# Kernel optimization log

Measured on AMD Instinct MI355X. Metric: run time of the kernel, lower is better.

## Reference

```python
import jax, jax.numpy as jnp
from jax import lax

D_MODEL = 2048
BATCH = 4
SEQ = 8192
DEPTH = 1

GRID_W = 64
CTX_LEN = 256
NH_A = 8
DK_A = 128
DV_A = 256
QK_A = NH_A * DK_A
V_A = NH_A * DV_A
CONV_W = 3
CHUNK = 64
M_INIT = -1e30
NH_B = 16
NKV_B = 4
HD_B = 128
Q_B = NH_B * HD_B
KV_B = NKV_B * HD_B
ROT_HALF = HD_B // 2
ROPE_THETA = 10000.0
Q_BLOCK = 128
EPS = 1e-6
ALPHA = (2 * DEPTH) ** 0.25
BETA = (8 * DEPTH) ** -0.25
KV_WIDTHS = (2 * QK_A, V_A, 4 * NH_A, KV_B, KV_B)
N_KV = 2 * QK_A + V_A + 4 * NH_A + 2 * KV_B
OUT_WIDTHS = (V_A, V_A, Q_B, Q_B, 2 * D_MODEL)
N_IN = N_KV + 2 * V_A + 2 * Q_B + 2 * D_MODEL


def _split(p, widths, start=0):
    outs = []
    off = start
    for w in widths:
        outs.append(p[..., off:off + w])
        off += w
    return outs


def layer_norm(x, w=None, b=None):
    xf = x.astype(jnp.float32)
    mu = xf.mean(-1, keepdims=True)
    var = jnp.mean(jnp.square(xf - mu), -1, keepdims=True)
    y = (xf - mu) * lax.rsqrt(var + EPS)
    if w is not None:
        y = y * w.astype(jnp.float32) + b.astype(jnp.float32)
    return y.astype(x.dtype)


def rms_norm(x, w):
    xf = x.astype(jnp.float32)
    y = xf * lax.rsqrt(jnp.mean(jnp.square(xf), -1, keepdims=True) + EPS)
    return (y * w.astype(jnp.float32)).astype(x.dtype)


def dwconv_centred(x, w, b):
    T = x.shape[1]
    pad = CONV_W // 2
    xp = jnp.pad(x, ((0, 0), (pad, CONV_W - 1 - pad), (0, 0)))
    y = b
    for j in range(CONV_W):
        y = y + xp[:, j:j + T] * w[j]
    return y


def rope_tables(n):
    rows_n = n // GRID_W
    row = jnp.repeat(jnp.arange(rows_n), GRID_W).astype(jnp.float32)
    col = jnp.tile(jnp.arange(GRID_W), rows_n).astype(jnp.float32)
    inv = ROPE_THETA ** (-jnp.arange(0, ROT_HALF, 2, dtype=jnp.float32) / ROT_HALF)
    ang_r = row[:, None] * inv[None]
    ang_c = col[:, None] * inv[None]
    return (jnp.cos(ang_r), jnp.sin(ang_r), jnp.cos(ang_c), jnp.sin(ang_c))


def _rot(xh, cos, sin):
    h = xh.shape[-1] // 2
    x1, x2 = xh[..., :h], xh[..., h:]
    cos = cos[None, :, None, :]
    sin = sin[None, :, None, :]
    return jnp.concatenate([x1 * cos - x2 * sin, x1 * sin + x2 * cos], axis=-1)


def apply_rope_2d(x, rope):
    cr, sr, cc, sc = rope
    xf = x.astype(jnp.float32)
    y = jnp.concatenate([_rot(xf[..., :ROT_HALF], cr, sr),
                         _rot(xf[..., ROT_HALF:], cc, sc)], axis=-1)
    return y.astype(x.dtype)


def zero_state(b):
    return (jnp.zeros((b, NH_A, DV_A, DK_A), jnp.float32),
            jnp.zeros((b, NH_A, DK_A), jnp.float32),
            jnp.full((b, NH_A), M_INIT, jnp.float32))


def mlstm_chunked(q, k, v, log_i, log_f, state):
    B, T, H, _ = q.shape
    nc = T // CHUNK

    def to_chunks(a):
        a = a.reshape((B, nc, CHUNK, H) + a.shape[3:])
        return jnp.moveaxis(a, (1, 3), (0, 2))

    tril = jnp.tril(jnp.ones((CHUNK, CHUNK), bool))

    def step(carry, xs):
        C0, n0, m0 = carry
        qc, kc, vc, ic, fc = xs
        b = jnp.cumsum(fc, axis=-1)
        d = jnp.where(tril, b[..., :, None] - b[..., None, :] + ic[..., None, :], -jnp.inf)
        m_inter = b + m0[..., None]
        m = jnp.maximum(m_inter, d.max(-1))
        w = jnp.exp(d - m[..., None])
        a = jnp.exp(m_inter - m)
        s = jnp.einsum('bhjd,bhsd->bhjs', qc, kc) * w
        num = (a[..., None] * jnp.einsum('bhvd,bhjd->bhjv', C0, qc)
               + jnp.einsum('bhjs,bhsv->bhjv', s, vc))
        den = a * jnp.einsum('bhd,bhjd->bhj', n0, qc) + s.sum(-1)
        h = num / jnp.maximum(jnp.abs(den), jnp.exp(-m))[..., None]
        m_end = m[..., -1]
        w_end = jnp.exp(b[..., -1:] - b + ic - m_end[..., None])
        a_end = a[..., -1]
        C = a_end[..., None, None] * C0 + jnp.einsum('bhs,bhsv,bhsd->bhvd', w_end, vc, kc)
        n = a_end[..., None] * n0 + jnp.einsum('bhs,bhsd->bhd', w_end, kc)
        return (C, n, m_end), h

    xs = tuple(to_chunks(a) for a in (q, k, v, log_i, log_f))
    state, h = lax.scan(step, state, xs)
    h = jnp.moveaxis(h, (0, 2), (1, 3)).reshape(B, T, H, v.shape[-1])
    return h, state


def mlstm_final_state(k, v, log_i, log_f):
    b = jnp.cumsum(log_f, axis=1)
    g = b[:, -1:] - b + log_i
    m = g.max(axis=1)
    w = jnp.exp(g - m[:, None])
    C = jnp.einsum('bth,bthv,bthd->bhvd', w, v, k)
    n = jnp.einsum('bth,bthd->bhd', w, k)
    return (C, n, m)


def _flip(*arrs):
    return [jnp.flip(a, axis=1) for a in arrs]


def mlstm_inputs(qk_pre, v_a, if_a, conv_w, conv_b, b_if):
    B, T = v_a.shape[:2]
    qk = jax.nn.silu(dwconv_centred(qk_pre, conv_w, conv_b)).astype(jnp.float32)
    q = qk[..., :QK_A].reshape(B, T, NH_A, DK_A)
    k = qk[..., QK_A:].reshape(B, T, NH_A, DK_A) * (DK_A ** -0.5)
    v = v_a.astype(jnp.float32).reshape(B, T, NH_A, DV_A)
    gt = (if_a + b_if).astype(jnp.float32).reshape(B, T, 4, NH_A)
    fwd = (gt[:, :, 0], jax.nn.log_sigmoid(gt[:, :, 1]))
    bwd = (gt[:, :, 2], jax.nn.log_sigmoid(gt[:, :, 3]))
    return q, k, v, fwd, bwd


def attn_kv(k_b, v_b, k_norm_w, rope):
    B, T = k_b.shape[:2]
    k = rms_norm(k_b.reshape(B, T, NKV_B, HD_B), k_norm_w)
    if rope is not None:
        k = apply_rope_2d(k, rope)
    return k, v_b.reshape(B, T, NKV_B, HD_B)


def attend_blocks(q, k_all, v_all):
    B, S = q.shape[:2]
    G = NH_B // NKV_B
    nb = S // Q_BLOCK
    qb = q.reshape(B, nb, Q_BLOCK, NKV_B, G, HD_B).transpose(1, 0, 2, 3, 4, 5)
    scale = HD_B ** -0.5

    def one(qblk):
        s = jnp.einsum('bqkgd,btkd->bkgqt', qblk, k_all).astype(jnp.float32) * scale
        p = jax.nn.softmax(s, axis=-1).astype(v_all.dtype)
        return jnp.einsum('bkgqt,btkd->bqkgd', p, v_all)

    o = lax.map(one, qb)
    return o.transpose(1, 0, 2, 3, 4, 5).reshape(B, S, Q_B)


def branch_merge(h_a, o_attn, o_a, z_a, z_b, g_logits, mh_norm_w, w_ba, w_bb, w_out):
    B, T = h_a.shape[:2]
    h = rms_norm(h_a, mh_norm_w.reshape(NH_A, DV_A)).reshape(B, T, V_A)
    y_a = (jax.nn.sigmoid(o_a) * h * jax.nn.silu(z_a)) @ w_ba
    y_b = (o_attn * jax.nn.silu(z_b)) @ w_bb
    g_a, g_b = jnp.split(g_logits, 2, axis=-1)
    return (jax.nn.sigmoid(g_a) * y_a + jax.nn.sigmoid(g_b) * y_b) @ w_out


def trunk_layer(x, ctx, c, c_ctx, rope, w_mod, b_mod, w_in, b_if, conv_w, conv_b,
                mh_norm_w, q_norm_w, k_norm_w, w_ba, w_bb, w_out, ln_w, ln_b, update_ctx):
    B, S = x.shape[:2]
    T_c = ctx.shape[1]
    shift, scale, gate = [m[:, None, :] for m in jnp.split(jax.nn.silu(c) @ w_mod + b_mod, 3, axis=-1)]
    shift_c, scale_c, gate_c = jnp.split(jax.nn.silu(c_ctx) @ w_mod + b_mod, 3, axis=-1)
    u = layer_norm(x) * (1 + scale) + shift
    u_c = layer_norm(ctx) * (1 + scale_c) + shift_c
    p = u @ w_in
    p_c = u_c @ (w_in if update_ctx else w_in[:, :N_KV])

    qk_c, va_c, if_c, kb_c, vb_c = _split(p_c, KV_WIDTHS)
    qc, kc, vc, gf_c, gb_c = mlstm_inputs(qk_c, va_c, if_c, conv_w, conv_b, b_if)
    k_bc, v_bc = attn_kv(kb_c, vb_c, k_norm_w, None)
    if update_ctx:
        h_cf, st_f = mlstm_chunked(qc, kc, vc, *gf_c, zero_state(B))
        h_cb, st_b = mlstm_chunked(*_flip(qc, kc, vc, *gb_c), zero_state(B))
        h_c = (h_cf + jnp.flip(h_cb, axis=1)).astype(ctx.dtype)
        o_ac, z_ac, q_bc, z_bc, g_c = _split(p_c, OUT_WIDTHS, N_KV)
        q_bc = rms_norm(q_bc.reshape(B, T_c, NH_B, HD_B), q_norm_w)
        o_attn_c = attend_blocks(q_bc, k_bc, v_bc)
        out_c = branch_merge(h_c, o_attn_c, o_ac, z_ac, z_bc, g_c, mh_norm_w, w_ba, w_bb, w_out)
        ctx_new = layer_norm(ALPHA * ctx + gate_c * out_c, ln_w, ln_b)
    else:
        st_f = mlstm_final_state(kc, vc, *gf_c)
        st_b = mlstm_final_state(*_flip(kc, vc, *gb_c))
        ctx_new = ctx

    qk_l, va_l, if_l, kb_l, vb_l = _split(p, KV_WIDTHS)
    o_a, z_a, q_b, z_b, g_l = _split(p, OUT_WIDTHS, N_KV)
    ql, kl, vl, gf_l, gb_l = mlstm_inputs(qk_l, va_l, if_l, conv_w, conv_b, b_if)
    h_f, _ = mlstm_chunked(ql, kl, vl, *gf_l, st_f)
    h_b, _ = mlstm_chunked(*_flip(ql, kl, vl, *gb_l), st_b)
    h_l = (h_f + jnp.flip(h_b, axis=1)).astype(x.dtype)

    q_l = apply_rope_2d(rms_norm(q_b.reshape(B, S, NH_B, HD_B), q_norm_w), rope)
    k_bl, v_bl = attn_kv(kb_l, vb_l, k_norm_w, rope)
    k_all = jnp.concatenate([k_bc, k_bl], axis=1)
    v_all = jnp.concatenate([v_bc, v_bl], axis=1)
    o_attn = attend_blocks(q_l, k_all, v_all)

    out = branch_merge(h_l, o_attn, o_a, z_a, z_b, g_l, mh_norm_w, w_ba, w_bb, w_out)
    x_new = layer_norm(ALPHA * x + gate * out, ln_w, ln_b)
    return x_new, ctx_new


def setup_inputs(seed: int = 0) -> dict:
    key = jax.random.key(seed)
    ks = jax.random.split(key, 20)
    D = D_MODEL
    nrm = jax.random.normal
    b_if_i = 0.1 * nrm(ks[8], (DEPTH, 2, 1, NH_A))
    b_if_f = 3.0 + 0.5 * nrm(ks[9], (DEPTH, 2, 1, NH_A))
    b_if = jnp.concatenate([b_if_i, b_if_f], axis=2).reshape(DEPTH, 4 * NH_A)
    return {
# ... rest of the reference not shown
```

## Files before the change

kernel.hip:

```cpp
#include <hip/hip_runtime.h>
#include <hip/hip_cooperative_groups.h>
#include <cstdio>
#include <cstdint>
namespace cg = cooperative_groups;

constexpr int DM = 2048, NB = 4, SEQ = 8192, CTXL = 256;
constexpr int M_TOK = NB * SEQ, M_CTX = NB * CTXL, M_ALL = M_TOK + M_CTX;
constexpr int SKV = CTXL + SEQ;
constexpr int N_IN = 17440, N1P = 17664;
constexpr float LN_EPS = 1e-6f;
constexpr float ALPHA_DN = 1.189207115002721f;
constexpr int LDS_BYTES = 132 * 1024;

constexpr size_t SZ_W2 = (size_t)2048 * 2048 * 2;
constexpr size_t SZ_ALL = (size_t)M_ALL * 2048 * 2;
constexpr size_t SZ_TOK = (size_t)M_TOK * 2048 * 2;
constexpr size_t SZ_KV = (size_t)NB * SKV * 512 * 2;
constexpr size_t OFF_WT_BA = 0, OFF_WT_BB = SZ_W2, OFF_WT_OUT = 2 * SZ_W2;
constexpr size_t OFF_MOD = 3 * SZ_W2;
constexpr size_t OFF_ROPE = OFF_MOD + 131072;
constexpr size_t OFF_U = OFF_ROPE + 32768;
constexpr size_t OFF_QAKA = OFF_U;
constexpr size_t OFF_QKPRE = OFF_U + SZ_ALL;
constexpr size_t OFF_HF = OFF_QKPRE, OFF_MERGED = OFF_QKPRE;
// ... 495 lines not shown
    auto r0 = __builtin_amdgcn_permlane32_swap(a0, b0, false, false); auto r1 = __builtin_amdgcn_permlane32_swap(a1, b1, false, false); \
    u32x4 w = {r0[0], r1[0], r0[1], r1[1]}; OUT = *reinterpret_cast<bf16x8*>(&w); } while (0)
  PK4(p0, 0, pa0); PK4(p0, 8, pa1); PK4(p1, 0, pa2); PK4(p1, 8, pa3);
#undef PK4
}
__device__ __forceinline__ void qkt(f32x16& p0, f32x16& p1, const char* Ks, const bf16x8* qr, int r32, int hi) {
  p0 = f32x16{}; p1 = f32x16{};
  for (int d0 = 0; d0 < 8; ++d0) { int cb = (d0 * 16 + hi * 8) * 2;
    bf16x8 b0 = *reinterpret_cast<const bf16x8*>(Ks + KSWZ(r32, cb));
    bf16x8 b1 = *reinterpret_cast<const bf16x8*>(Ks + KSWZ(32 + r32, cb));
    p0 = __builtin_amdgcn_mfma_f32_32x32x16_bf16(b0, qr[d0], p0, 0, 0, 0);
    p1 = __builtin_amdgcn_mfma_f32_32x32x16_bf16(b1, qr[d0], p1, 0, 0, 0); }
}
__device__ __forceinline__ int v_st(int k, int c) { const int kk = (k & ~0xC) | ((k & 4) << 1) | ((k & 8) >> 1); return ((kk >> 3) * 4 + (c >> 5)) * 512 + ((kk & 7) * 32 + (c & 31)) * 2; }
__device__ __forceinline__ int v_rd_base(int lane) { return ((lane & 3) << 3) | (((lane >> 2) & 3) << 6) | (((lane >> 4) & 1) << 5) | (((lane >> 5) & 1) << 8); }
constexpr int v_rd_off(int d0, int ks, int half) { return d0 * 512 + ks * 4096 + half * 2048; }
template <int OFF> __device__ __forceinline__ s16x4 tr_read(int vb) {
  s16x4 r; asm volatile("ds_read_b64_tr_b16 %0, %1 offset:%2" : "=&v"(r) : "v"(vb), "i"(OFF) : "memory"); return r;
}
#define PKLH(L, H) (bf16x8){L[0], L[1], L[2], L[3], H[0], H[1], H[2], H[3]}
template <int D0> __device__ __forceinline__ void pv_one(f32x16& od, int vb, bf16x8 pa0, bf16x8 pa1, bf16x8 pa2, bf16x8 pa3) {
  const s16x4 l0 = tr_read<v_rd_off(D0, 0, 0)>(vb), h0 = tr_read<v_rd_off(D0, 0, 1)>(vb), l1 = tr_read<v_rd_off(D0, 1, 0)>(vb), h1 = tr_read<v_rd_off(D0, 1, 1)>(vb);
  const s16x4 l2 = tr_read<v_rd_off(D0, 2, 0)>(vb), h2 = tr_read<v_rd_off(D0, 2, 1)>(vb), l3 = tr_read<v_rd_off(D0, 3, 0)>(vb), h3 = tr_read<v_rd_off(D0, 3, 1)>(vb);
  asm volatile("s_waitcnt lgkmcnt(0)" ::: "memory"); SBAR();
  od = __builtin_amdgcn_mfma_f32_32x32x16_bf16(pa0, PKLH(l0, h0), od, 0, 0, 0);
  od = __builtin_amdgcn_mfma_f32_32x32x16_bf16(pa1, PKLH(l1, h1), od, 0, 0, 0);
  od = __builtin_amdgcn_mfma_f32_32x32x16_bf16(pa2, PKLH(l2, h2), od, 0, 0, 0);
  od = __builtin_amdgcn_mfma_f32_32x32x16_bf16(pa3, PKLH(l3, h3), od, 0, 0, 0);
}
__device__ __forceinline__ void pv_d0(f32x16* o, int vb, bf16x8 pa0, bf16x8 pa1, bf16x8 pa2, bf16x8 pa3) {
  pv_one<0>(o[0], vb, pa0, pa1, pa2, pa3); pv_one<1>(o[1], vb, pa0, pa1, pa2, pa3); pv_one<2>(o[2], vb, pa0, pa1, pa2, pa3); pv_one<3>(o[3], vb, pa0, pa1, pa2, pa3);
}
__device__ __forceinline__ void attn_dense_body(bf16_t* __restrict__ Qb, const bf16_t* __restrict__ Kh, const bf16_t* __restrict__ Vh, int seq, char* lds) {
  int tid_l = threadIdx.x; asm volatile("" : "+v"(tid_l)); const int tid = tid_l, wid = tid >> 6, lane = tid & 63, r32 = lane & 31, hi = lane >> 5;
  char* V_lds = lds; char* K_lds = lds + 2 * SHM_V;
  float* wsf = (float*)(lds + 2 * SHM_V + 2 * SHM_K) + wid * 64; float* li_l = wsf; float* al_l = wsf + 32;
  float m_reg = -1e30f, l_reg = 0; f32x16 o[4] = {}; bf16x8 qr[8];
  const bf16_t* Qw = Qb + (long)(wid * QBLK + r32) * LDQ + hi * 8;
#pragma unroll
  for (int d0 = 0; d0 < 8; ++d0) qr[d0] = *reinterpret_cast<const bf16x8*>(Qw + d0 * 16);
  const int sr = tid >> 4, sc = (tid & 15) * 8, vst0 = v_st(sr, sc), vst1 = v_st(32 + sr, sc);
  const int vb0 = (int)(uintptr_t)V_lds + v_rd_base(lane);
  struct { bf16x8 vs0, vs1, ks0, ks1; } sr_[1];
#define SLOAD(i, k0) do { sr_[i].vs0 = *reinterpret_cast<const bf16x8*>(&Vh[(long)((k0) + sr) * LDK + sc]); sr_[i].vs1 = *reinterpret_cast<const bf16x8*>(&Vh[(long)((k0) + 32 + sr) * LDK + sc]); \
    sr_[i].ks0 = *reinterpret_cast<const bf16x8*>(&Kh[(long)((k0) + sr) * LDK + sc]); sr_[i].ks1 = *reinterpret_cast<const bf16x8*>(&Kh[(long)((k0) + 32 + sr) * LDK + sc]); } while (0)
#define SWRITE(b, i) do { *(bf16x8*)(V_lds + (b) * SHM_V + vst0) = sr_[i].vs0;          \
    *(bf16x8*)(V_lds + (b) * SHM_V + vst1) = sr_[i].vs1; int kc = sc * 2;               \
    *(bf16x8*)(K_lds + (b) * SHM_K + KSWZ(sr, kc)) = sr_[i].ks0;                       \
    *(bf16x8*)(K_lds + (b) * SHM_K + KSWZ(32 + sr, kc)) = sr_[i].ks1; } while (0)
#define SWAIT() asm volatile("s_waitcnt vmcnt(0)" ::: "memory")
#define RESC(a) do { if (__any((a) < 1.f)) { if (hi == 0) al_l[r32] = (a); asm volatile("s_waitcnt lgkmcnt(0)" ::: "memory"); \
    for (int d = 0; d < 4; ++d) for (int r = 0; r < 16; ++r) o[d][r] *= al_l[crow(r, hi)]; } } while (0)
  f32x16 pA0, pA1, pB0, pB1; float mnA, mnB, alA, alB; bf16x8 pa0, pa1, pa2, pa3; const int NT = seq / KVBLK;
  constexpr int SE = 0, SO = 0;
  SLOAD(SE, 0); asm volatile("s_waitcnt vmcnt(0)" ::: "memory"); SWRITE(0, SE); __syncthreads();
  qkt(pA0, pA1, K_lds, qr, r32, hi); partialSM(pA0, pA1, m_reg, mnA, alA);
  SLOAD(SO, KVBLK);
  SWAIT(); SWRITE(1, SO); __syncthreads();
  for (int j = 1; j + 1 < NT; j += 2) {
    SBAR(); qkt(pB0, pB1, K_lds + SHM_K, qr, r32, hi);
    finishSM(pA0, pA1, alA, l_reg, pa0, pa1, pa2, pa3); SBAR();
    SLOAD(SO, (j + 1) * KVBLK); SBAR();
    pv_d0(o, vb0, pa0, pa1, pa2, pa3); partialSM(pB0, pB1, m_reg, mnB, alB);
    __syncthreads(); SWAIT(); SWRITE(0, SE);
    RESC(alB); __syncthreads();
    SBAR(); qkt(pA0, pA1, K_lds, qr, r32, hi);
    finishSM(pB0, pB1, alB, l_reg, pa0, pa1, pa2, pa3); SBAR();
    SLOAD(SE, (j + 2) * KVBLK); SBAR();
    pv_d0(o, vb0 + (int)SHM_V, pa0, pa1, pa2, pa3); partialSM(pA0, pA1, m_reg, mnA, alA);
    __syncthreads(); SWAIT(); SWRITE(1, SO);
    RESC(alA); __syncthreads();
  }
  SBAR(); qkt(pB0, pB1, K_lds + SHM_K, qr, r32, hi);
  finishSM(pA0, pA1, alA, l_reg, pa0, pa1, pa2, pa3); SBAR();
  pv_d0(o, vb0, pa0, pa1, pa2, pa3); partialSM(pB0, pB1, m_reg, mnB, alB);
  __syncthreads(); RESC(alB);
  finishSM(pB0, pB1, alB, l_reg, pa0, pa1, pa2, pa3); SBAR();
  pv_d0(o, vb0 + (int)SHM_V, pa0, pa1, pa2, pa3);
  if (hi == 0) li_l[r32] = l_reg; asm volatile("s_waitcnt lgkmcnt(0)" ::: "memory");
  float rli[16];
#pragma unroll
  for (int r = 0; r < 16; ++r) rli[r] = __builtin_amdgcn_rcpf(li_l[crow(r, hi)]);
  bf16_t* qo = Qb + (long)(wid * QBLK + 4 * hi) * LDQ + r32; const bf16_t* zo = qo + (long)((OFF_ZB - OFF_QB) / 2);
#pragma unroll
  for (int r = 0; r < 16; ++r) { const int ro = ((r & 3) + 8 * (r >> 2)) * LDQ;
    const float z0 = bf2f(zo[ro]), z1 = bf2f(zo[ro + 32]), z2 = bf2f(zo[ro + 64]), z3 = bf2f(zo[ro + 96]);
    const float v0 = o[0][r] * rli[r] * z0, v1 = o[1][r] * rli[r] * z1, v2 = o[2][r] * rli[r] * z2, v3 = o[3][r] * rli[r] * z3;
    qo[ro] = (bf16_t)(cvtpk(v0, v0) & 0xffffu); qo[ro + 32] = (bf16_t)(cvtpk(v1, v1) & 0xffffu); qo[ro + 64] = (bf16_t)(cvtpk(v2, v2) & 0xffffu); qo[ro + 96] = (bf16_t)(cvtpk(v3, v3) & 0xffffu);
    asm volatile("" ::: "memory"); }
#undef SLOAD
#undef SWRITE
#undef SWAIT
#undef RESC
}
}

namespace ml {
using att::crow; using att::cvtpk; using att::v_st; using att::v_rd_base; using att::v_rd_off; using att::tr_read;
constexpr int O_QS = 0, O_KS = 17408, O_C0 = 34816, O_KTR = 52224, O_VTR = 68608, O_SP = 84992, O_F = 94208;
constexpr int NCH = 132;
template <int KS> __device__ __forceinline__ bf16x8 trfrag(int vb) {
  const s16x4 l = tr_read<v_rd_off(0, KS, 0)>(vb), h = tr_read<v_rd_off(0, KS, 1)>(vb);
  asm volatile("s_waitcnt lgkmcnt(0)" ::: "memory"); SBAR();
  return PKLH(l, h);
}
__device__ __forceinline__ bf16x8 scale_frag(bf16x8 v, const float* we) {
  const u32x4 w = *reinterpret_cast<const u32x4*>(&v); float f[8]; unpack8(w, f);
  const float4 s0 = *(const float4*)we, s1 = *(const float4*)(we + 4);
  f[0] *= s0.x; f[1] *= s0.y; f[2] *= s0.z; f[3] *= s0.w; f[4] *= s1.x; f[5] *= s1.y; f[6] *= s1.z; f[7] *= s1.w;
  const u32x4 o = pack8(f); return *reinterpret_cast<const bf16x8*>(&o);
}
__device__ __forceinline__ int chunk_row0(int c, int b, bool rev) {
  if (!rev) return c < 4 ? M_TOK + b * CTXL + 64 * c : b * SEQ + 64 * (c - 4);
  return c < 4 ? M_TOK + b * CTXL + 64 * (3 - c) : b * SEQ + 64 * (131 - c);
}
__device__ __forceinline__ void gate_scan(float gi, float gf, float bi, float bfb, float& m0, float* S, int lane, int jn) {
  const float li = gi + bi, xf = gf + bfb; const float lf = fminf(xf, 0.f) - log1pf(__expf(-fabsf(xf)));
  float bb = lf;
#pragma unroll
  for (int o = 1; o < 64; o <<= 1) { const float t = __shfl_up(bb, o); if (lane >= o) bb += t; }
  const float g = li - bb; float cm = g;
#pragma unroll
  for (int o = 1; o < 64; o <<= 1) { const float t = __shfl_up(cm, o); if (lane >= o) cm = fmaxf(cm, t); }
  const float Mx = fmaxf(m0, cm), m = bb + Mx, a = __expf(m0 - Mx), em = __expf(-m);
  const float bL = __shfl(bb, 63), ML = __shfl(Mx, 63), aend = __shfl(a, 63);
  S[jn] = g; S[64 + jn] = Mx; S[128 + jn] = a; S[192 + jn] = em; S[256 + jn] = __expf(g - ML); if (lane == 0) S[320] = aend;
  m0 = bL + ML;
}
__device__ void mlstm_scan(const Params& p, char* lds, int item) {
  int tid_l = threadIdx.x; asm volatile("" : "+v"(tid_l)); const int tid = tid_l, wid = __builtin_amdgcn_readfirstlane(tid >> 6), lane = tid & 63, r32 = lane & 31, hi = lane >> 5;
  const int dir = item & 1, vs = (item >> 1) & 3, bh = item >> 3, b = bh >> 3, h = bh & 7;
  const bool rev = dir != 0, flip = !rev;
  const bf16_t* QK = (const bf16_t*)(p.ws + OFF_QAKA); const bf16_t* VA = (const bf16_t*)(p.ws + OFF_VA); const float* GT = (const float*)(p.ws + OFF_GATES);
  bf16_t* H = (bf16_t*)(p.ws + (rev ? OFF_HB : OFF_HF));
  float* F = (float*)(lds + O_F); float *NQ = F + 768, *RS = F + 832, *N0 = F + 960;
  for (int i = tid; i < 64 * 272 / 4; i += 512) ((unsigned*)(lds + O_C0))[i] = 0u;
  if (tid < 128) N0[tid] = 0.f;
  f32x16 cacc = {}; f32x16 acc1 = {}; float nreg = 0.f, m0 = -1e30f;
  const float bi = p.in[7][dir * 16 + h], bfb = p.in[7][dir * 16 + 8 + h];
  const int qrow0 = tid >> 4, qc = (tid & 15) * 8, vrow = tid >> 3, vc = (tid & 7) * 8;
  const int jnat = 63 - lane, jg = flip ? lane : jnat;
  bf16x8 q0, q1, k0, k1, v0; float gi1 = 0.f, gf1 = 0.f, gi2 = 0.f, gf2 = 0.f;
  u32x2 hw0 = {0u, 0u}, hw1 = {0u, 0u}, hw2 = {0u, 0u}, hw3 = {0u, 0u}; bf16_t* hpend = nullptr;
  { const int R0 = chunk_row0(0, b, rev); const bf16_t* qp = QK + (size_t)(R0 + qrow0) * 2048 + h * 128 + qc;
    q0 = *(const bf16x8*)qp; q1 = *(const bf16x8*)(qp + 32 * 2048); k0 = *(const bf16x8*)(qp + 1024); k1 = *(const bf16x8*)(qp + 1024 + 32 * 2048);
    v0 = *(const bf16x8*)(VA + (size_t)(R0 + vrow) * 2048 + h * 256 + vs * 64 + vc);
    if (wid == 0) { const float g0i = GT[(size_t)(R0 + jg) * 32 + dir * 16 + h], g0f = GT[(size_t)(R0 + jg) * 32 + dir * 16 + 8 + h];
      const int R1 = chunk_row0(1, b, rev); gi1 = GT[(size_t)(R1 + jg) * 32 + dir * 16 + h]; gf1 = GT[(size_t)(R1 + jg) * 32 + dir * 16 + 8 + h];
      gate_scan(g0i, g0f, bi, bfb, m0, F, lane, jnat); } }
  const int w4 = wid & 3, t_hi = w4 >> 1, t_lo = w4 & 1;
  for (int c = 0; c < NCH; ++c) {
    const int R0 = chunk_row0(c, b, rev); const bool isctx = c < 4;
    float* S = F + (c & 1) * 384; float *G = S, *MX = S + 64, *A = S + 128, *EM = S + 192, *WE = S + 256;
    __syncthreads();
    { const int ra = flip ? 63 - qrow0 : qrow0, rb = flip ? 31 - qrow0 : qrow0 + 32, rv = flip ? 63 - vrow : vrow;
    *(bf16x8*)(lds + O_QS + ra * 272 + qc * 2) = q0; *(bf16x8*)(lds + O_QS + rb * 272 + qc * 2) = q1;
    *(bf16x8*)(lds + O_KS + ra * 272 + qc * 2) = k0; *(bf16x8*)(lds + O_KS + rb * 272 + qc * 2) = k1;
    *(bf16x8*)(lds + O_KTR + v_st(ra, qc)) = k0; *(bf16x8*)(lds + O_KTR + v_st(rb, qc)) = k1;
    *(bf16x8*)(lds + O_VTR + v_st(rv, vc)) = v0; }
    if (hpend) { *(u32x2*)(hpend) = hw0; *(u32x2*)(hpend + 8) = hw1; *(u32x2*)(hpend + 16) = hw2; *(u32x2*)(hpend + 24) = hw3; hpend = nullptr; }
    if (c + 1 < NCH) { const int R1 = chunk_row0(c + 1, b, rev); const bf16_t* qp = QK + (size_t)(R1 + qrow0) * 2048 + h * 128 + qc;
      q0 = *(const bf16x8*)qp; q1 = *(const bf16x8*)(qp + 32 * 2048); k0 = *(const bf16x8*)(qp + 1024); k1 = *(const bf16x8*)(qp + 1024 + 32 * 2048);
      v0 = *(const bf16x8*)(VA + (size_t)(R1 + vrow) * 2048 + h * 256 + vs * 64 + vc); }
    if (wid == 0 && c + 2 < NCH) { const int R2 = chunk_row0(c + 2, b, rev); gi2 = GT[(size_t)(R2 + jg) * 32 + dir * 16 + h]; gf2 = GT[(size_t)(R2 + jg) * 32 + dir * 16 + 8 + h]; }
    __syncthreads();
    if (wid < 4) {
      f32x16 pS = {};
      const char* ka = lds + O_KS + (32 * t_hi + r32) * 272 + hi * 16; const char* qb = lds + O_QS + (32 * t_lo + r32) * 272 + hi * 16;
#pragma unroll
      for (int d0 = 0; d0 < 8; ++d0) pS = __builtin_amdgcn_mfma_f32_32x32x16_bf16(*(const bf16x8*)(ka + d0 * 32), *(const bf16x8*)(qb + d0 * 32), pS, 0, 0, 0);
      const int j = 32 * t_lo + r32; const float mxj = MX[j]; float ps = 0.f;
#pragma unroll
      for (int r = 0; r < 16; ++r) { const int s = 32 * t_hi + crow(r, hi); const bool ok = (s >= j);
        const float arg = ok ? (G[s] - mxj) : -1e30f; const float wv = __builtin_amdgcn_exp2f(arg * 1.4426950408889634f); pS[r] *= wv; ps += pS[r]; }
      ps += __shfl_xor(ps, 32); if (hi == 0) RS[t_hi * 64 + j] = ps;
#pragma unroll
      for (int g4 = 0; g4 < 4; ++g4) { u32x2 w; w.x = cvtpk(pS[4 * g4], pS[4 * g4 + 1]); w.y = cvtpk(pS[4 * g4 + 2], pS[4 * g4 + 3]);
        *(u32x2*)(lds + O_SP + j * 144 + (32 * t_hi + 8 * g4 + 4 * hi) * 2) = w; }
    } else {
      acc1 = f32x16{};
      const char* ca = lds + O_C0 + (32 * t_hi + r32) * 272 + hi * 16; const char* qb = lds + O_QS + (32 * t_lo + r32) * 272 + hi * 16;
#pragma unroll
      for (int d0 = 0; d0 < 8; ++d0) acc1 = __builtin_amdgcn_mfma_f32_32x32x16_bf16(*(const bf16x8*)(ca + d0 * 32), *(const bf16x8*)(qb + d0 * 32), acc1, 0, 0, 0);
      const int t4 = tid - 256, jq = t4 >> 2, part = t4 & 3; float sum = 0.f;
      const char* qrow = lds + O_QS + jq * 272 + part * 64;
#pragma unroll
      for (int i = 0; i < 4; ++i) { float f[8]; unpack8(*(const u32x4*)(qrow + 16 * i), f);
#pragma unroll
        for (int e = 0; e < 8; ++e) sum += f[e] * N0[part * 32 + 8 * i + e]; }
      sum += __shfl_xor(sum, 1); sum += __shfl_xor(sum, 2); if (part == 0) NQ[jq] = sum;
    }
    __syncthreads();
    const float aend = S[320];
    if (wid == 0 && c + 1 < NCH) { gate_scan(gi1, gf1, bi, bfb, m0, F + ((c + 1) & 1) * 384, lane, jnat); gi1 = gi2; gf1 = gf2; }
    if (wid >= 4) {
      f32x16 acc2 = {};
      const int vbv = (int)(uintptr_t)(lds + O_VTR) + v_rd_base(lane) + t_hi * 512;
      const char* sb = lds + O_SP + (32 * t_lo + r32) * 144 + hi * 16;
      const s16x4 l0 = tr_read<v_rd_off(0, 0, 0)>(vbv), h0 = tr_read<v_rd_off(0, 0, 1)>(vbv), l1 = tr_read<v_rd_off(0, 1, 0)>(vbv), h1 = tr_read<v_rd_off(0, 1, 1)>(vbv);
      const s16x4 l2 = tr_read<v_rd_off(0, 2, 0)>(vbv), h2 = tr_read<v_rd_off(0, 2, 1)>(vbv), l3 = tr_read<v_rd_off(0, 3, 0)>(vbv), h3 = tr_read<v_rd_off(0, 3, 1)>(vbv);
      const bf16x8 s0 = *(const bf16x8*)(sb), s1 = *(const bf16x8*)(sb + 32), s2 = *(const bf16x8*)(sb + 64), s3 = *(const bf16x8*)(sb + 96);
      asm volatile("s_waitcnt lgkmcnt(0)" ::: "memory"); SBAR();
      acc2 = __builtin_amdgcn_mfma_f32_32x32x16_bf16(PKLH(l0, h0), s0, acc2, 0, 0, 0);
      acc2 = __builtin_amdgcn_mfma_f32_32x32x16_bf16(PKLH(l1, h1), s1, acc2, 0, 0, 0);
      acc2 = __builtin_amdgcn_mfma_f32_32x32x16_bf16(PKLH(l2, h2), s2, acc2, 0, 0, 0);
      acc2 = __builtin_amdgcn_mfma_f32_32x32x16_bf16(PKLH(l3, h3), s3, acc2, 0, 0, 0);
      const int j = 32 * t_lo + r32; const float aj = A[j]; const float den = aj * NQ[j] + RS[j] + RS[64 + j];
      const float inv = 1.0f / fmaxf(fabsf(den), EM[j]);
      if (!isctx) { hpend = H + (size_t)(R0 + (flip ? 63 - j : j)) * 2048 + h * 256 + vs * 64 + 32 * t_hi + 4 * hi;
#define HPK(g4) (u32x2){cvtpk((aj * acc1[4 * g4] + acc2[4 * g4]) * inv, (aj * acc1[4 * g4 + 1] + acc2[4 * g4 + 1]) * inv), cvtpk((aj * acc1[4 * g4 + 2] + acc2[4 * g4 + 2]) * inv, (aj * acc1[4 * g4 + 3] + acc2[4 * g4 + 3]) * inv)}
        hw0 = HPK(0); hw1 = HPK(1); hw2 = HPK(2); hw3 = HPK(3);
#undef HPK
      }
    }
    if (wid == 2 || wid == 3) { const int d = tid - 128; float s = 0.f;
#pragma unroll 8
      for (int si = 0; si < 64; ++si) s += WE[si] * bf2f(*(const bf16_t*)(lds + O_KS + si * 272 + d * 2));
      nreg = aend * nreg + s; N0[d] = nreg; }
    { const int dt = wid & 3, vt2 = wid >> 2;
      const int kb = (int)(uintptr_t)(lds + O_KTR) + v_rd_base(lane) + dt * 512;
      const int vb2 = (int)(uintptr_t)(lds + O_VTR) + v_rd_base(lane) + vt2 * 512;
      const s16x4 kl0 = tr_read<v_rd_off(0, 0, 0)>(kb), kh0 = tr_read<v_rd_off(0, 0, 1)>(kb), kl1 = tr_read<v_rd_off(0, 1, 0)>(kb), kh1 = tr_read<v_rd_off(0, 1, 1)>(kb);
      const s16x4 kl2 = tr_read<v_rd_off(0, 2, 0)>(kb), kh2 = tr_read<v_rd_off(0, 2, 1)>(kb), kl3 = tr_read<v_rd_off(0, 3, 0)>(kb), kh3 = tr_read<v_rd_off(0, 3, 1)>(kb);
      const s16x4 vl0 = tr_read<v_rd_off(0, 0, 0)>(vb2), vh0 = tr_read<v_rd_off(0, 0, 1)>(vb2), vl1 = tr_read<v_rd_off(0, 1, 0)>(vb2), vh1 = tr_read<v_rd_off(0, 1, 1)>(vb2);
      const s16x4 vl2 = tr_read<v_rd_off(0, 2, 0)>(vb2), vh2 = tr_read<v_rd_off(0, 2, 1)>(vb2), vl3 = tr_read<v_rd_off(0, 3, 0)>(vb2), vh3 = tr_read<v_rd_off(0, 3, 1)>(vb2);
      asm volatile("s_waitcnt lgkmcnt(0)" ::: "memory"); SBAR();
#pragma unroll
      for (int r = 0; r < 16; ++r) cacc[r] *= aend;
      cacc = __builtin_amdgcn_mfma_f32_32x32x16_bf16(PKLH(kl0, kh0), scale_frag(PKLH(vl0, vh0), WE + 0 + 8 * hi), cacc, 0, 0, 0);
      cacc = __builtin_amdgcn_mfma_f32_32x32x16_bf16(PKLH(kl1, kh1), scale_frag(PKLH(vl1, vh1), WE + 16 + 8 * hi), cacc, 0, 0, 0);
      cacc = __builtin_amdgcn_mfma_f32_32x32x16_bf16(PKLH(kl2, kh2), scale_frag(PKLH(vl2, vh2), WE + 32 + 8 * hi), cacc, 0, 0, 0);
      cacc = __builtin_amdgcn_mfma_f32_32x32x16_bf16(PKLH(kl3, kh3), scale_frag(PKLH(vl3, vh3), WE + 48 + 8 * hi), cacc, 0, 0, 0);
#pragma unroll
      for (int g4 = 0; g4 < 4; ++g4) { u32x2 w; w.x = cvtpk(cacc[4 * g4], cacc[4 * g4 + 1]); w.y = cvtpk(cacc[4 * g4 + 2], cacc[4 * g4 + 3]);
        *(u32x2*)(lds + O_C0 + (32 * vt2 + r32) * 272 + (32 * dt + 8 * g4 + 4 * hi) * 2) = w; }
    }
  }
  if (hpend) { *(u32x2*)(hpend) = hw0; *(u32x2*)(hpend + 8) = hw1; *(u32x2*)(hpend + 16) = hw2; *(u32x2*)(hpend + 24) = hw3; }
  __syncthreads();
}
}

__device__ void phase4_mixers(const Params& p, char* lds) {
  for (int item = blockIdx.x; item < 256; item += gridDim.x) ml::mlstm_scan(p, lds, item);
  bf16_t* QB = (bf16_t*)(p.ws + OFF_QB);
  const bf16_t* KA = (const bf16_t*)(p.ws + OFF_KALL); const bf16_t* VAl = (const bf16_t*)(p.ws + OFF_VALL);
  for (int i = blockIdx.x; i < 2048; i += gridDim.x) {
    const int g = i >> 7, b = g >> 2, kvh = g & 3, hq = kvh * 4 + ((i >> 5) & 3), qb = i & 31;
    const size_t qoff = (size_t)(b * SEQ + qb * 256) * 2048 + hq * 128, koff = (size_t)b * SKV * 512 + kvh * 128;
    att::attn_dense_body(QB + qoff, KA + koff, VAl + koff, SKV, lds);
    __syncthreads();
  }
}

#define GRID_SYNC() do { asm volatile("s_waitcnt vmcnt(0) lgkmcnt(0)" ::: "memory"); grid.sync(); } while (0)
__global__ void __launch_bounds__(512, 2) fwd_megakernel(Params p) {
  extern __shared__ __attribute__((aligned(16))) unsigned char lds[];
  cg::grid_group grid = cg::this_grid();
  unsigned char* ws = p.ws;
  PG8_LAS unsigned char* lds3 = (PG8_LAS unsigned char*)lds;
  phase0_prep(p, lds);
  GRID_SYNC();
  phase1_ln_mod(p);
  GRID_SYNC();
  { pg8::Gemm g{(const bf16_t*)(ws + OFF_U), (const bf16_t*)(ws + OFF_WT_IN), M_ALL, N1P, 2048}; InProjOrder S; S.init((int)gridDim.x, (int)blockIdx.x);
    Epi1 E{ws, (unsigned char*)p.out}; pg8::gemm_phase<Epi1, InProjOrder>(lds3, g, S, E); }
  GRID_SYNC();
  phase3_elem(p);
  GRID_SYNC();
  phase4_mixers(p, (char*)lds);
  GRID_SYNC();
  phase5_gate(p);
  GRID_SYNC();
  { pg8::Gemm g{(const bf16_t*)(ws + OFF_OZ), (const bf16_t*)(ws + OFF_WT_BA), M_TOK, 2048, 2048}; pg8::StaticOrder S; S.init(M_TOK, 2048, (int)gridDim.x, (int)blockIdx.x);
    Epi2a E{(bf16_t*)(ws + OFF_TMP), (const bf16_t*)p.out}; pg8::gemm_phase<Epi2a, pg8::StaticOrder>(lds3, g, S, E); }
  __syncthreads();
  { pg8::Gemm g{(const bf16_t*)(ws + OFF_QB), (const bf16_t*)(ws + OFF_WT_BB), M_TOK, 2048, 2048}; pg8::StaticOrder S; S.init(M_TOK, 2048, (int)gridDim.x, (int)blockIdx.x);
    Epi2b E{(const bf16_t*)(ws + OFF_TMP), (const bf16_t*)p.out + (size_t)M_TOK * 2048, (bf16_t*)(ws + OFF_MERGED)}; pg8::gemm_phase<Epi2b, pg8::StaticOrder>(lds3, g, S, E); }
  GRID_SYNC();
  { pg8::Gemm g{(const bf16_t*)(ws + OFF_MERGED), (const bf16_t*)(ws + OFF_WT_OUT), M_TOK, 2048, 2048}; pg8::StaticOrder S; S.init(M_TOK, 2048, (int)gridDim.x, (int)blockIdx.x);
    Epi3 E{p.in[0], (const float*)(ws + OFF_MOD), p.out}; pg8::gemm_phase<Epi3, pg8::StaticOrder>(lds3, g, S, E); }
  GRID_SYNC();
  phase8_final_ln(p);
}

extern "C" void kernel_launch(void* const* d_in, const int* in_sizes, int n_in, void* d_out, int out_size, void* d_ws, size_t ws_size, hipStream_t stream) {
  static int grid_blocks = 0;
  if (!grid_blocks) {
    if (n_in != 18 || out_size != M_TOK * DM || ws_size < WS_END) { fprintf(stderr, "kernel_launch: unexpected shapes (n_in %d out %d ws %zu need %zu)\n", n_in, out_size, ws_size, (size_t)WS_END); grid_blocks = -1; return; }
    int dev = 0, cus = 0, per_cu = 0;
    (void)hipGetDevice(&dev);
    (void)hipDeviceGetAttribute(&cus, hipDeviceAttributeMultiprocessorCount, dev);
    (void)hipFuncSetAttribute((const void*)fwd_megakernel, hipFuncAttributeMaxDynamicSharedMemorySize, LDS_BYTES);
    (void)hipOccupancyMaxActiveBlocksPerMultiprocessor(&per_cu, fwd_megakernel, 512, LDS_BYTES);
    if (per_cu < 1) per_cu = 1;
    grid_blocks = cus * per_cu;
  }
  if (grid_blocks < 0) return;
  Params p{};
  for (int i = 0; i < 18; ++i) p.in[i] = (const float*)d_in[i];
  p.out = (float*)d_out; p.ws = (unsigned char*)d_ws;
  void* args[] = {&p};
  hipError_t e = hipLaunchCooperativeKernel((void*)fwd_megakernel, dim3(grid_blocks), dim3(512), args, LDS_BYTES, stream);
  if (e != hipSuccess) fprintf(stderr, "cooperative launch failed: %s (grid %d)\n", hipGetErrorString(e), grid_blocks);
}
```

Baseline: 7.137 ms.

## Widen mLSTM scan items to 128 value columns and co-schedule with attention

Each mLSTM scan work item now covers 128 value columns instead of 64, which halves the item count to 128. All eight waves now do the inter-chunk and intra-chunk MFMAs, and a pre-scaled V copy in LDS replaces the per-fragment gate scaling in the state update. With a 256-block grid, the attention tiles are placed by a fixed schedule so blocks that skip scan work start attention early. The change also swaps log1pf for the fast __logf, batches the z-gate loads in the attention epilogue, and simplifies gate prefetching. In exchange it uses more LDS and registers, and the softplus becomes slightly less accurate.

```diff
diff --git a/kernel.hip b/kernel.hip
--- a/kernel.hip
+++ b/kernel.hip
@@ -601,12 +601,15 @@
 #pragma unroll
   for (int r = 0; r < 16; ++r) rli[r] = __builtin_amdgcn_rcpf(li_l[crow(r, hi)]);
   bf16_t* qo = Qb + (long)(wid * QBLK + 4 * hi) * LDQ + r32; const bf16_t* zo = qo + (long)((OFF_ZB - OFF_QB) / 2);
+  unsigned short zz[64];
 #pragma unroll
   for (int r = 0; r < 16; ++r) { const int ro = ((r & 3) + 8 * (r >> 2)) * LDQ;
-    const float z0 = bf2f(zo[ro]), z1 = bf2f(zo[ro + 32]), z2 = bf2f(zo[ro + 64]), z3 = bf2f(zo[ro + 96]);
-    const float v0 = o[0][r] * rli[r] * z0, v1 = o[1][r] * rli[r] * z1, v2 = o[2][r] * rli[r] * z2, v3 = o[3][r] * rli[r] * z3;
-    qo[ro] = (bf16_t)(cvtpk(v0, v0) & 0xffffu); qo[ro + 32] = (bf16_t)(cvtpk(v1, v1) & 0xffffu); qo[ro + 64] = (bf16_t)(cvtpk(v2, v2) & 0xffffu); qo[ro + 96] = (bf16_t)(cvtpk(v3, v3) & 0xffffu);
-    asm volatile("" ::: "memory"); }
+    zz[4 * r] = zo[ro]; zz[4 * r + 1] = zo[ro + 32]; zz[4 * r + 2] = zo[ro + 64]; zz[4 * r + 3] = zo[ro + 96]; }
+  asm volatile("" ::: "memory");
+#pragma unroll
+  for (int r = 0; r < 16; ++r) { const int ro = ((r & 3) + 8 * (r >> 2)) * LDQ;
+    const float v0 = o[0][r] * rli[r] * bf2f(zz[4 * r]), v1 = o[1][r] * rli[r] * bf2f(zz[4 * r + 1]), v2 = o[2][r] * rli[r] * bf2f(zz[4 * r + 2]), v3 = o[3][r] * rli[r] * bf2f(zz[4 * r + 3]);
+    qo[ro] = (bf16_t)(cvtpk(v0, v0) & 0xffffu); qo[ro + 32] = (bf16_t)(cvtpk(v1, v1) & 0xffffu); qo[ro + 64] = (bf16_t)(cvtpk(v2, v2) & 0xffffu); qo[ro + 96] = (bf16_t)(cvtpk(v3, v3) & 0xffffu); }
 #undef SLOAD
 #undef SWRITE
 #undef SWAIT
@@ -616,7 +619,7 @@
 
 namespace ml {
 using att::crow; using att::cvtpk; using att::v_st; using att::v_rd_base; using att::v_rd_off; using att::tr_read;
-constexpr int O_QS = 0, O_KS = 17408, O_C0 = 34816, O_KTR = 52224, O_VTR = 68608, O_SP = 84992, O_F = 94208;
+constexpr int O_QS = 0, O_KS = 17408, O_C0 = 34816, O_KTR = 69632, O_VTR = 86016, O_VW = 102400, O_SP = 118784, O_F = 128000;
 constexpr int NCH = 132;
 template <int KS> __device__ __forceinline__ bf16x8 trfrag(int vb) {
   const s16x4 l = tr_read<v_rd_off(0, KS, 0)>(vb), h = tr_read<v_rd_off(0, KS, 1)>(vb);
@@ -634,7 +637,7 @@
   return c < 4 ? M_TOK + b * CTXL + 64 * (3 - c) : b * SEQ + 64 * (131 - c);
 }
 __device__ __forceinline__ void gate_scan(float gi, float gf, float bi, float bfb, float& m0, float* S, int lane, int jn) {
-  const float li = gi + bi, xf = gf + bfb; const float lf = fminf(xf, 0.f) - log1pf(__expf(-fabsf(xf)));
+  const float li = gi + bi, xf = gf + bfb; const float lf = fminf(xf, 0.f) - __logf(1.0f + __expf(-fabsf(xf)));
   float bb = lf;
 #pragma unroll
   for (int o = 1; o < 64; o <<= 1) { const float t = __shfl_up(bb, o); if (lane >= o) bb += t; }
@@ -648,40 +651,49 @@
 }
 __device__ void mlstm_scan(const Params& p, char* lds, int item) {
   int tid_l = threadIdx.x; asm volatile("" : "+v"(tid_l)); const int tid = tid_l, wid = __builtin_amdgcn_readfirstlane(tid >> 6), lane = tid & 63, r32 = lane & 31, hi = lane >> 5;
-  const int dir = item & 1, vs = (item >> 1) & 3, bh = item >> 3, b = bh >> 3, h = bh & 7;
+  const int dir = item & 1, vs = (item >> 1) & 1, bh = item >> 2, b = bh >> 3, h = bh & 7;
   const bool rev = dir != 0, flip = !rev;
   const bf16_t* QK = (const bf16_t*)(p.ws + OFF_QAKA); const bf16_t* VA = (const bf16_t*)(p.ws + OFF_VA); const float* GT = (const float*)(p.ws + OFF_GATES);
   bf16_t* H = (bf16_t*)(p.ws + (rev ? OFF_HB : OFF_HF));
   float* F = (float*)(lds + O_F); float *NQ = F + 768, *RS = F + 832, *N0 = F + 960;
-  for (int i = tid; i < 64 * 272 / 4; i += 512) ((unsigned*)(lds + O_C0))[i] = 0u;
+  for (int i = tid; i < 128 * 272 / 4; i += 512) ((unsigned*)(lds + O_C0))[i] = 0u;
   if (tid < 128) N0[tid] = 0.f;
-  f32x16 cacc = {}; f32x16 acc1 = {}; float nreg = 0.f, m0 = -1e30f;
+  f32x16 cacc0 = {}, cacc1 = {}; f32x16 acc1 = {}; float nreg = 0.f, m0 = -1e30f;
   const float bi = p.in[7][dir * 16 + h], bfb = p.in[7][dir * 16 + 8 + h];
-  const int qrow0 = tid >> 4, qc = (tid & 15) * 8, vrow = tid >> 3, vc = (tid & 7) * 8;
+  const int qrow0 = tid >> 4, qc = (tid & 15) * 8;
   const int jnat = 63 - lane, jg = flip ? lane : jnat;
-  bf16x8 q0, q1, k0, k1, v0; float gi1 = 0.f, gf1 = 0.f, gi2 = 0.f, gf2 = 0.f;
+  bf16x8 q0, q1, k0, k1, v0, v1; float gi1 = 0.f, gf1 = 0.f;
   u32x2 hw0 = {0u, 0u}, hw1 = {0u, 0u}, hw2 = {0u, 0u}, hw3 = {0u, 0u}; bf16_t* hpend = nullptr;
-  { const int R0 = chunk_row0(0, b, rev); const bf16_t* qp = QK + (size_t)(R0 + qrow0) * 2048 + h * 128 + qc;
+  { const int R0 = chunk_row0(0, b, rev); const bf16_t* qp = QK + (size_t)(R0 + qrow0) * 2048 + h * 128 + qc; const bf16_t* vp = VA + (size_t)(R0 + qrow0) * 2048 + h * 256 + vs * 128 + qc;
     q0 = *(const bf16x8*)qp; q1 = *(const bf16x8*)(qp + 32 * 2048); k0 = *(const bf16x8*)(qp + 1024); k1 = *(const bf16x8*)(qp + 1024 + 32 * 2048);
-    v0 = *(const bf16x8*)(VA + (size_t)(R0 + vrow) * 2048 + h * 256 + vs * 64 + vc);
+    v0 = *(const bf16x8*)vp; v1 = *(const bf16x8*)(vp + 32 * 2048);
     if (wid == 0) { const float g0i = GT[(size_t)(R0 + jg) * 32 + dir * 16 + h], g0f = GT[(size_t)(R0 + jg) * 32 + dir * 16 + 8 + h];
       const int R1 = chunk_row0(1, b, rev); gi1 = GT[(size_t)(R1 + jg) * 32 + dir * 16 + h]; gf1 = GT[(size_t)(R1 + jg) * 32 + dir * 16 + 8 + h];
       gate_scan(g0i, g0f, bi, bfb, m0, F, lane, jnat); } }
   const int w4 = wid & 3, t_hi = w4 >> 1, t_lo = w4 & 1;
+  const int vt = wid >> 1, jt = wid & 1;
   for (int c = 0; c < NCH; ++c) {
     const int R0 = chunk_row0(c, b, rev); const bool isctx = c < 4;
     float* S = F + (c & 1) * 384; float *G = S, *MX = S + 64, *A = S + 128, *EM = S + 192, *WE = S + 256;
     __syncthreads();
-    { const int ra = flip ? 63 - qrow0 : qrow0, rb = flip ? 31 - qrow0 : qrow0 + 32, rv = flip ? 63 - vrow : vrow;
+    { const int ra = flip ? 63 - qrow0 : qrow0, rb = flip ? 31 - qrow0 : qrow0 + 32;
     *(bf16x8*)(lds + O_QS + ra * 272 + qc * 2) = q0; *(bf16x8*)(lds + O_QS + rb * 272 + qc * 2) = q1;
     *(bf16x8*)(lds + O_KS + ra * 272 + qc * 2) = k0; *(bf16x8*)(lds + O_KS + rb * 272 + qc * 2) = k1;
     *(bf16x8*)(lds + O_KTR + v_st(ra, qc)) = k0; *(bf16x8*)(lds + O_KTR + v_st(rb, qc)) = k1;
-    *(bf16x8*)(lds + O_VTR + v_st(rv, vc)) = v0; }
+    *(bf16x8*)(lds + O_VTR + v_st(ra, qc)) = v0; *(bf16x8*)(lds + O_VTR + v_st(rb, qc)) = v1;
+    { const float wa = WE[ra], wb = WE[rb]; float f[8];
+      unpack8(*reinterpret_cast<const u32x4*>(&v0), f);
+#pragma unroll
+      for (int e = 0; e < 8; ++e) f[e] *= wa;
+      *(u32x4*)(lds + O_VW + v_st(ra, qc)) = pack8(f);
+      unpack8(*reinterpret_cast<const u32x4*>(&v1), f);
+#pragma unroll
+      for (int e = 0; e < 8; ++e) f[e] *= wb;
+      *(u32x4*)(lds + O_VW + v_st(rb, qc)) = pack8(f); } }
     if (hpend) { *(u32x2*)(hpend) = hw0; *(u32x2*)(hpend + 8) = hw1; *(u32x2*)(hpend + 16) = hw2; *(u32x2*)(hpend + 24) = hw3; hpend = nullptr; }
-    if (c + 1 < NCH) { const int R1 = chunk_row0(c + 1, b, rev); const bf16_t* qp = QK + (size_t)(R1 + qrow0) * 2048 + h * 128 + qc;
+    if (c + 1 < NCH) { const int R1 = chunk_row0(c + 1, b, rev); const bf16_t* qp = QK + (size_t)(R1 + qrow0) * 2048 + h * 128 + qc; const bf16_t* vp = VA + (size_t)(R1 + qrow0) * 2048 + h * 256 + vs * 128 + qc;
       q0 = *(const bf16x8*)qp; q1 = *(const bf16x8*)(qp + 32 * 2048); k0 = *(const bf16x8*)(qp + 1024); k1 = *(const bf16x8*)(qp + 1024 + 32 * 2048);
-      v0 = *(const bf16x8*)(VA + (size_t)(R1 + vrow) * 2048 + h * 256 + vs * 64 + vc); }
-    if (wid == 0 && c + 2 < NCH) { const int R2 = chunk_row0(c + 2, b, rev); gi2 = GT[(size_t)(R2 + jg) * 32 + dir * 16 + h]; gf2 = GT[(size_t)(R2 + jg) * 32 + dir * 16 + 8 + h]; }
+      v0 = *(const bf16x8*)vp; v1 = *(const bf16x8*)(vp + 32 * 2048); }
     __syncthreads();
     if (wid < 4) {
       f32x16 pS = {};
@@ -697,10 +709,6 @@
       for (int g4 = 0; g4 < 4; ++g4) { u32x2 w; w.x = cvtpk(pS[4 * g4], pS[4 * g4 + 1]); w.y = cvtpk(pS[4 * g4 + 2], pS[4 * g4 + 3]);
         *(u32x2*)(lds + O_SP + j * 144 + (32 * t_hi + 8 * g4 + 4 * hi) * 2) = w; }
     } else {
-      acc1 = f32x16{};
-      const char* ca = lds + O_C0 + (32 * t_hi + r32) * 272 + hi * 16; const char* qb = lds + O_QS + (32 * t_lo + r32) * 272 + hi * 16;
-#pragma unroll
-      for (int d0 = 0; d0 < 8; ++d0) acc1 = __builtin_amdgcn_mfma_f32_32x32x16_bf16(*(const bf16x8*)(ca + d0 * 32), *(const bf16x8*)(qb + d0 * 32), acc1, 0, 0, 0);
       const int t4 = tid - 256, jq = t4 >> 2, part = t4 & 3; float sum = 0.f;
       const char* qrow = lds + O_QS + jq * 272 + part * 64;
 #pragma unroll
@@ -709,13 +717,18 @@
         for (int e = 0; e < 8; ++e) sum += f[e] * N0[part * 32 + 8 * i + e]; }
       sum += __shfl_xor(sum, 1); sum += __shfl_xor(sum, 2); if (part == 0) NQ[jq] = sum;
     }
+    { acc1 = f32x16{};
+      const char* ca = lds + O_C0 + (32 * vt + r32) * 272 + hi * 16; const char* qb = lds + O_QS + (32 * jt + r32) * 272 + hi * 16;
+#pragma unroll
+      for (int d0 = 0; d0 < 8; ++d0) acc1 = __builtin_amdgcn_mfma_f32_32x32x16_bf16(*(const bf16x8*)(ca + d0 * 32), *(const bf16x8*)(qb + d0 * 32), acc1, 0, 0, 0); }
     __syncthreads();
     const float aend = S[320];
-    if (wid == 0 && c + 1 < NCH) { gate_scan(gi1, gf1, bi, bfb, m0, F + ((c + 1) & 1) * 384, lane, jnat); gi1 = gi2; gf1 = gf2; }
-    if (wid >= 4) {
+    if (wid == 0 && c + 1 < NCH) { gate_scan(gi1, gf1, bi, bfb, m0, F + ((c + 1) & 1) * 384, lane, jnat);
+      if (c + 2 < NCH) { const int R2 = chunk_row0(c + 2, b, rev); gi1 = GT[(size_t)(R2 + jg) * 32 + dir * 16 + h]; gf1 = GT[(size_t)(R2 + jg) * 32 + dir * 16 + 8 + h]; } }
+    {
       f32x16 acc2 = {};
-      const int vbv = (int)(uintptr_t)(lds + O_VTR) + v_rd_base(lane) + t_hi * 512;
-      const char* sb = lds + O_SP + (32 * t_lo + r32) * 144 + hi * 16;
+      const int vbv = (int)(uintptr_t)(lds + O_VTR) + v_rd_base(lane) + vt * 512;
+      const char* sb = lds + O_SP + (32 * jt + r32) * 144 + hi * 16;
       const s16x4 l0 = tr_read<v_rd_off(0, 0, 0)>(vbv), h0 = tr_read<v_rd_off(0, 0, 1)>(vbv), l1 = tr_read<v_rd_off(0, 1, 0)>(vbv), h1 = tr_read<v_rd_off(0, 1, 1)>(vbv);
       const s16x4 l2 = tr_read<v_rd_off(0, 2, 0)>(vbv), h2 = tr_read<v_rd_off(0, 2, 1)>(vbv), l3 = tr_read<v_rd_off(0, 3, 0)>(vbv), h3 = tr_read<v_rd_off(0, 3, 1)>(vbv);
       const bf16x8 s0 = *(const bf16x8*)(sb), s1 = *(const bf16x8*)(sb + 32), s2 = *(const bf16x8*)(sb + 64), s3 = *(const bf16x8*)(sb + 96);
@@ -724,9 +737,9 @@
       acc2 = __builtin_amdgcn_mfma_f32_32x32x16_bf16(PKLH(l1, h1), s1, acc2, 0, 0, 0);
       acc2 = __builtin_amdgcn_mfma_f32_32x32x16_bf16(PKLH(l2, h2), s2, acc2, 0, 0, 0);
       acc2 = __builtin_amdgcn_mfma_f32_32x32x16_bf16(PKLH(l3, h3), s3, acc2, 0, 0, 0);
-      const int j = 32 * t_lo + r32; const float aj = A[j]; const float den = aj * NQ[j] + RS[j] + RS[64 + j];
+      const int j = 32 * jt + r32; const float aj = A[j]; const float den = aj * NQ[j] + RS[j] + RS[64 + j];
       const float inv = 1.0f / fmaxf(fabsf(den), EM[j]);
-      if (!isctx) { hpend = H + (size_t)(R0 + (flip ? 63 - j : j)) * 2048 + h * 256 + vs * 64 + 32 * t_hi + 4 * hi;
+      if (!isctx) { hpend = H + (size_t)(R0 + (flip ? 63 - j : j)) * 2048 + h * 256 + vs * 128 + 32 * vt + 4 * hi;
 #define HPK(g4) (u32x2){cvtpk((aj * acc1[4 * g4] + acc2[4 * g4]) * inv, (aj * acc1[4 * g4 + 1] + acc2[4 * g4 + 1]) * inv), cvtpk((aj * acc1[4 * g4 + 2] + acc2[4 * g4 + 2]) * inv, (aj * acc1[4 * g4 + 3] + acc2[4 * g4 + 3]) * inv)}
         hw0 = HPK(0); hw1 = HPK(1); hw2 = HPK(2); hw3 = HPK(3);
 #undef HPK
@@ -736,23 +749,32 @@
 #pragma unroll 8
       for (int si = 0; si < 64; ++si) s += WE[si] * bf2f(*(const bf16_t*)(lds + O_KS + si * 272 + d * 2));
       nreg = aend * nreg + s; N0[d] = nreg; }
-    { const int dt = wid & 3, vt2 = wid >> 2;
+    { const int dt = wid & 3, vp2 = (wid >> 2) * 2;
       const int kb = (int)(uintptr_t)(lds + O_KTR) + v_rd_base(lane) + dt * 512;
-      const int vb2 = (int)(uintptr_t)(lds + O_VTR) + v_rd_base(lane) + vt2 * 512;
+      const int vb2 = (int)(uintptr_t)(lds + O_VW) + v_rd_base(lane) + vp2 * 512;
       const s16x4 kl0 = tr_read<v_rd_off(0, 0, 0)>(kb), kh0 = tr_read<v_rd_off(0, 0, 1)>(kb), kl1 = tr_read<v_rd_off(0, 1, 0)>(kb), kh1 = tr_read<v_rd_off(0, 1, 1)>(kb);
       const s16x4 kl2 = tr_read<v_rd_off(0, 2, 0)>(kb), kh2 = tr_read<v_rd_off(0, 2, 1)>(kb), kl3 = tr_read<v_rd_off(0, 3, 0)>(kb), kh3 = tr_read<v_rd_off(0, 3, 1)>(kb);
       const s16x4 vl0 = tr_read<v_rd_off(0, 0, 0)>(vb2), vh0 = tr_read<v_rd_off(0, 0, 1)>(vb2), vl1 = tr_read<v_rd_off(0, 1, 0)>(vb2), vh1 = tr_read<v_rd_off(0, 1, 1)>(vb2);
       const s16x4 vl2 = tr_read<v_rd_off(0, 2, 0)>(vb2), vh2 = tr_read<v_rd_off(0, 2, 1)>(vb2), vl3 = tr_read<v_rd_off(0, 3, 0)>(vb2), vh3 = tr_read<v_rd_off(0, 3, 1)>(vb2);
+      const s16x4 wl0 = tr_read<v_rd_off(1, 0, 0)>(vb2), wh0 = tr_read<v_rd_off(1, 0, 1)>(vb2), wl1 = tr_read<v_rd_off(1, 1, 0)>(vb2), wh1 = tr_read<v_rd_off(1, 1, 1)>(vb2);
+      const s16x4 wl2 = tr_read<v_rd_off(1, 2, 0)>(vb2), wh2 = tr_read<v_rd_off(1, 2, 1)>(vb2), wl3 = tr_read<v_rd_off(1, 3, 0)>(vb2), wh3 = tr_read<v_rd_off(1, 3, 1)>(vb2);
       asm volatile("s_waitcnt lgkmcnt(0)" ::: "memory"); SBAR();
 #pragma unroll
-      for (int r = 0; r < 16; ++r) cacc[r] *= aend;
-      cacc = __builtin_amdgcn_mfma_f32_32x32x16_bf16(PKLH(kl0, kh0), scale_frag(PKLH(vl0, vh0), WE + 0 + 8 * hi), cacc, 0, 0, 0);
-      cacc = __builtin_amdgcn_mfma_f32_32x32x16_bf16(PKLH(kl1, kh1), scale_frag(PKLH(vl1, vh1), WE + 16 + 8 * hi), cacc, 0, 0, 0);
-      cacc = __builtin_amdgcn_mfma_f32_32x32x16_bf16(PKLH(kl2, kh2), scale_frag(PKLH(vl2, vh2), WE + 32 + 8 * hi), cacc, 0, 0, 0);
-      cacc = __builtin_amdgcn_mfma_f32_32x32x16_bf16(PKLH(kl3, kh3), scale_frag(PKLH(vl3, vh3), WE + 48 + 8 * hi), cacc, 0, 0, 0);
-#pragma unroll
-      for (int g4 = 0; g4 < 4; ++g4) { u32x2 w; w.x = cvtpk(cacc[4 * g4], cacc[4 * g4 + 1]); w.y = cvtpk(cacc[4 * g4 + 2], cacc[4 * g4 + 3]);
-        *(u32x2*)(lds + O_C0 + (32 * vt2 + r32) * 272 + (32 * dt + 8 * g4 + 4 * hi) * 2) = w; }
+      for (int r = 0; r < 16; ++r) { cacc0[r] *= aend; cacc1[r] *= aend; }
+      const bf16x8 ka0 = PKLH(kl0, kh0), ka1 = PKLH(kl1, kh1), ka2 = PKLH(kl2, kh2), ka3 = PKLH(kl3, kh3);
+      cacc0 = __builtin_amdgcn_mfma_f32_32x32x16_bf16(ka0, PKLH(vl0, vh0), cacc0, 0, 0, 0);
+      cacc1 = __builtin_amdgcn_mfma_f32_32x32x16_bf16(ka0, PKLH(wl0, wh0), cacc1, 0, 0, 0);
+      cacc0 = __builtin_amdgcn_mfma_f32_32x32x16_bf16(ka1, PKLH(vl1, vh1), cacc0, 0, 0, 0);
+      cacc1 = __builtin_amdgcn_mfma_f32_32x32x16_bf16(ka1, PKLH(wl1, wh1), cacc1, 0, 0, 0);
+      cacc0 = __builtin_amdgcn_mfma_f32_32x32x16_bf16(ka2, PKLH(vl2, vh2), cacc0, 0, 0, 0);
+      cacc1 = __builtin_amdgcn_mfma_f32_32x32x16_bf16(ka2, PKLH(wl2, wh2), cacc1, 0, 0, 0);
+      cacc0 = __builtin_amdgcn_mfma_f32_32x32x16_bf16(ka3, PKLH(vl3, vh3), cacc0, 0, 0, 0);
+      cacc1 = __builtin_amdgcn_mfma_f32_32x32x16_bf16(ka3, PKLH(wl3, wh3), cacc1, 0, 0, 0);
+#pragma unroll
+      for (int g4 = 0; g4 < 4; ++g4) { u32x2 w; w.x = cvtpk(cacc0[4 * g4], cacc0[4 * g4 + 1]); w.y = cvtpk(cacc0[4 * g4 + 2], cacc0[4 * g4 + 3]);
+        *(u32x2*)(lds + O_C0 + (32 * vp2 + r32) * 272 + (32 * dt + 8 * g4 + 4 * hi) * 2) = w;
+        u32x2 x; x.x = cvtpk(cacc1[4 * g4], cacc1[4 * g4 + 1]); x.y = cvtpk(cacc1[4 * g4 + 2], cacc1[4 * g4 + 3]);
+        *(u32x2*)(lds + O_C0 + (32 * vp2 + 32 + r32) * 272 + (32 * dt + 8 * g4 + 4 * hi) * 2) = x; }
     }
   }
   if (hpend) { *(u32x2*)(hpend) = hw0; *(u32x2*)(hpend + 8) = hw1; *(u32x2*)(hpend + 16) = hw2; *(u32x2*)(hpend + 24) = hw3; }
@@ -761,10 +783,15 @@
 }
 
 __device__ void phase4_mixers(const Params& p, char* lds) {
-  for (int item = blockIdx.x; item < 256; item += gridDim.x) ml::mlstm_scan(p, lds, item);
   bf16_t* QB = (bf16_t*)(p.ws + OFF_QB);
   const bf16_t* KA = (const bf16_t*)(p.ws + OFF_KALL); const bf16_t* VAl = (const bf16_t*)(p.ws + OFF_VALL);
-  for (int i = blockIdx.x; i < 2048; i += gridDim.x) {
+  const bool sched = gridDim.x == 256; const int bx = blockIdx.x;
+  for (int item = bx; item < 128; item += gridDim.x) ml::mlstm_scan(p, lds, item);
+  const int nslots = sched ? 9 : (2048 + (int)gridDim.x - 1) / (int)gridDim.x;
+  for (int sl = (sched && bx < 128) ? 2 : 0; sl < nslots; ++sl) {
+    int i;
+    if (sched) i = sl < 2 ? sl * 128 + (bx - 128) : 256 + (sl - 2) * 256 + (bx < 128 ? 128 + bx : bx - 128);
+    else { i = sl * (int)gridDim.x + bx; if (i >= 2048) break; }
     const int g = i >> 7, b = g >> 2, kvh = g & 3, hq = kvh * 4 + ((i >> 5) & 3), qb = i & 31;
     const size_t qoff = (size_t)(b * SEQ + qb * 256) * 2048 + hq * 128, koff = (size_t)b * SKV * 512 + kvh * 128;
     att::attn_dense_body(QB + qoff, KA + koff, VAl + koff, SKV, lds);
```

Measured after the change: 7.068 ms. No clear change (-1.0%).
